# Optimization experiments

Hardware: AMD Instinct MI355X
Metric: run time of the kernel (lower is better)

## Reference

```python
"""Hybrid parallel-branch backbone block for a flow-matching generator over latent tokens.

Each layer: adaLN-modulated pre-RMSNorm -> ONE combined input projection whose columns feed three
parallel token mixers (A: FNet 2-D Fourier mixing, B: multi-head latent attention with decoupled
2-D axial rotary key and QK-norm, C: Conformer convolution module), each widened with a SiLU gate
path, projected to D_MODEL, merged by per-channel sigmoid gates (Griffin-style), then ONE output
projection and an adaLN gate on the residual. Context tokens (un-noised prefix) share all layer
weights, are modulated by c_ctx, and read only context; latent tokens read context + latent.

Inputs : x (BATCH, SEQ, D_MODEL), c (BATCH, D_MODEL), ctx (BATCH, CTX_LEN, D_MODEL), c_ctx (D_MODEL,),
         per-layer parameters stacked along a leading DEPTH axis.
Output : latent stream (BATCH, SEQ, D_MODEL).
"""
import jax, jax.numpy as jnp
from jax import lax

D_MODEL = 4096
BATCH = 2
SEQ = 8192
DEPTH = 2

GRID_W = 64
CTX_LEN = 256
F_DIM = 1024
N_HEADS = 16
Q_LORA = 768
KV_LORA = 512
QK_NOPE = 128
QK_ROPE = 64
V_DIM = 128
QK_DIM = QK_NOPE + QK_ROPE
MLA_DIM = N_HEADS * V_DIM
ROPE_BASE = 10000.0
Q_BLOCK = 128
C_DIM = 1024
CONV_W = 31
N_BRANCH = 3
EPS = 1e-6

OFF_F = 0
OFF_F_GATE = OFF_F + F_DIM
OFF_Q = OFF_F_GATE + F_DIM
OFF_KV = OFF_Q + Q_LORA
OFF_KROPE = OFF_KV + KV_LORA
OFF_M_GATE = OFF_KROPE + QK_ROPE
OFF_GLU = OFF_M_GATE + MLA_DIM
OFF_C_GATE = OFF_GLU + 2 * C_DIM
OFF_MERGE = OFF_C_GATE + C_DIM
N_IN = OFF_MERGE + N_BRANCH * D_MODEL


def rms_norm(x, g):
    xf = x.astype(jnp.float32)
    y = xf * lax.rsqrt(jnp.mean(xf * xf, axis=-1, keepdims=True) + EPS)
    return (y * g.astype(jnp.float32)).astype(x.dtype)


def layer_norm(x, g, b):
    xf = x.astype(jnp.float32)
    mu = jnp.mean(xf, axis=-1, keepdims=True)
    d = xf - mu
    var = jnp.mean(d * d, axis=-1, keepdims=True)
    return (d * lax.rsqrt(var + EPS) * g.astype(jnp.float32) + b.astype(jnp.float32)).astype(x.dtype)


def rope_half(x, pos):
    half = x.shape[-1] // 2
    inv = ROPE_BASE ** (-jnp.arange(half, dtype=jnp.float32) / half)
    ang = pos.astype(jnp.float32)[:, None] * inv[None, :]
    cos = jnp.cos(ang)[:, None, :].astype(x.dtype)
    sin = jnp.sin(ang)[:, None, :].astype(x.dtype)
    x1, x2 = x[..., :half], x[..., half:]
    return jnp.concatenate([x1 * cos - x2 * sin, x1 * sin + x2 * cos], axis=-1)


def axial_rope(x, rows, cols):
    h = x.shape[-1] // 2
    return jnp.concatenate([rope_half(x[..., :h], rows), rope_half(x[..., h:], cols)], axis=-1)


def mla_queries(cq, q_a_norm, w_uq, q_norm, rows, cols):
    b, s, _ = cq.shape
    q = (rms_norm(cq, q_a_norm) @ w_uq).reshape(b, s, N_HEADS, QK_DIM)
    q = rms_norm(q, q_norm)
    if rows is None:
        return q
    return jnp.concatenate([q[..., :QK_NOPE], axial_rope(q[..., QK_NOPE:], rows, cols)], axis=-1)


def mla_keys_values(ckv, k_rope, kv_a_norm, w_ukv, k_norm, rows, cols):
    b, s, _ = ckv.shape
    kv = (rms_norm(ckv, kv_a_norm) @ w_ukv).reshape(b, s, N_HEADS, QK_NOPE + V_DIM)
    k_nope, v = kv[..., :QK_NOPE], kv[..., QK_NOPE:]
    k_r = jnp.broadcast_to(k_rope[:, :, None, :], (b, s, N_HEADS, QK_ROPE))
    k = rms_norm(jnp.concatenate([k_nope, k_r], axis=-1), k_norm)
    if rows is not None:
        k = jnp.concatenate([k[..., :QK_NOPE], axial_rope(k[..., QK_NOPE:], rows, cols)], axis=-1)
    return k, v


def attend(q, k, v):
    s = jnp.einsum('bqhd,bkhd->bhqk', q, k).astype(jnp.float32) * (QK_DIM ** -0.5)
    p = jax.nn.softmax(s, axis=-1).astype(v.dtype)
    return jnp.einsum('bhqk,bkhd->bqhd', p, v)


def blocked_attend(q, k, v):
    b, s, h, dh = q.shape
    nb = s // Q_BLOCK
    qb = q.reshape(b, nb, Q_BLOCK, h, dh).transpose(1, 0, 2, 3, 4)
    ob = lax.map(lambda blk: attend(blk, k, v), qb)
    return ob.transpose(1, 0, 2, 3, 4).reshape(b, s, h * V_DIM)


def fourier_mix(u, w_fnet):
    z = jnp.fft.fft2(u.astype(jnp.float32), axes=(1, 2), norm='ortho').real.astype(u.dtype)
    return z @ w_fnet


def conformer_conv(glu_in, conv_w, conv_b, cln_g, cln_b, w_pw2):
    a, g = jnp.split(glu_in, 2, axis=-1)
    u = a * jax.nn.sigmoid(g)
    u = lax.conv_general_dilated(u, conv_w[:, None, :], window_strides=(1,),
                                 padding=((CONV_W // 2, CONV_W // 2),),
                                 dimension_numbers=('NWC', 'WIO', 'NWC'),
                                 feature_group_count=C_DIM) + conv_b
    u = jax.nn.silu(layer_norm(u, cln_g, cln_b))
    return u @ w_pw2


def mix_and_merge(z, attn, w_fnet, conv_w, conv_b, cln_g, cln_b, w_pw2, w_br_f, w_br_m, w_br_c, w_out):
    y_f = fourier_mix(z[..., OFF_F:OFF_F_GATE], w_fnet) * jax.nn.silu(z[..., OFF_F_GATE:OFF_Q])
    y_m = attn * jax.nn.silu(z[..., OFF_M_GATE:OFF_GLU])
    y_c = conformer_conv(z[..., OFF_GLU:OFF_C_GATE], conv_w, conv_b, cln_g, cln_b, w_pw2) \
        * jax.nn.silu(z[..., OFF_C_GATE:OFF_MERGE])
    g_f, g_m, g_c = jnp.split(jax.nn.sigmoid(z[..., OFF_MERGE:]), N_BRANCH, axis=-1)
    merged = g_f * (y_f @ w_br_f) + g_m * (y_m @ w_br_m) + g_c * (y_c @ w_br_c)
    return merged @ w_out


def setup_inputs(seed: int = 0) -> dict:
    key = jax.random.key(seed)
    ks = jax.random.split(key, 24)
    L, D = DEPTH, D_MODEL
    nrm = lambda k, shape, scale: jax.random.normal(k, shape, dtype=jnp.float32) * scale
    gain = lambda k, shape: 1.0 + 0.05 * jax.random.normal(k, shape, dtype=jnp.float32)
    return {
        'x': nrm(ks[0], (BATCH, SEQ, D), 1.0),
        'c': nrm(ks[1], (BATCH, D), 1.0),
        'ctx': nrm(ks[2], (BATCH, CTX_LEN, D), 1.0),
        'c_ctx': nrm(ks[3], (D,), 1.0),
        'norm_g': gain(ks[4], (L, D)),
        'w_ada': nrm(ks[5], (L, D, 3 * D), 0.5 * D ** -0.5),
        'b_ada': nrm(ks[6], (L, 3 * D), 0.02),
        'w_in': nrm(ks[7], (L, D, N_IN), D ** -0.5),
        'q_a_norm': gain(ks[8], (L, Q_LORA)),
        'w_uq': nrm(ks[9], (L, Q_LORA, N_HEADS * QK_DIM), Q_LORA ** -0.5),
        'kv_a_norm': gain(ks[10], (L, KV_LORA)),
        'w_ukv': nrm(ks[11], (L, KV_LORA, N_HEADS * (QK_NOPE + V_DIM)), KV_LORA ** -0.5),
        'q_norm': gain(ks[12], (L, QK_DIM)),
        'k_norm': gain(ks[13], (L, QK_DIM)),
        'w_fnet': nrm(ks[14], (L, F_DIM, F_DIM), F_DIM ** -0.5),
        'conv_w': nrm(ks[15], (L, CONV_W, C_DIM), CONV_W ** -0.5),
        'conv_b': nrm(ks[16], (L, C_DIM), 0.02),
        'cln_g': gain(ks[17], (L, C_DIM)),
        'cln_b': nrm(ks[18], (L, C_DIM), 0.02),
        'w_pw2': nrm(ks[19], (L, C_DIM, C_DIM), C_DIM ** -0.5),
        'w_br_f': nrm(ks[20], (L, F_DIM, D), F_DIM ** -0.5),
        'w_br_m': nrm(ks[21], (L, MLA_DIM, D), MLA_DIM ** -0.5),
        'w_br_c': nrm(ks[22], (L, C_DIM, D), C_DIM ** -0.5),
        'w_out': nrm(ks[23], (L, D, D), D ** -0.5),
    }


def reference(x, c, ctx, c_ctx, norm_g, w_ada, b_ada, w_in, q_a_norm, w_uq, kv_a_norm, w_ukv,
              q_norm, k_norm, w_fnet, conv_w, conv_b, cln_g, cln_b, w_pw2, w_br_f, w_br_m,
              w_br_c, w_out):
    b, n_tok, _ = x.shape
    n_ctx = ctx.shape[1]
    n_rows = n_tok // GRID_W
    rows = jnp.repeat(jnp.arange(n_rows, dtype=jnp.int32), GRID_W)
    cols = jnp.tile(jnp.arange(GRID_W, dtype=jnp.int32), n_rows)
    xl, xc = x, ctx
    for l in range(DEPTH):
        last = l == DEPTH - 1
        shift_l, scale_l, gate_l = jnp.split(jax.nn.silu(c) @ w_ada[l] + b_ada[l], 3, axis=-1)
        n_mod_c = 2 if last else 3
        mod_c = jax.nn.silu(c_ctx) @ w_ada[l][:, :n_mod_c * D_MODEL] + b_ada[l][:n_mod_c * D_MODEL]
        shift_c, scale_c = mod_c[:D_MODEL], mod_c[D_MODEL:2 * D_MODEL]
        hl = rms_norm(xl, norm_g[l]) * (1 + scale_l[:, None, :]) + shift_l[:, None, :]
        hc = rms_norm(xc, norm_g[l]) * (1 + scale_c) + shift_c
        zl = hl @ w_in[l]
        if last:
            zkv_c = hc @ w_in[l][:, OFF_KV:OFF_M_GATE]
        else:
            zc = hc @ w_in[l]
            zkv_c = zc[..., OFF_KV:OFF_M_GATE]
        kc, vc = mla_keys_values(zkv_c[..., :KV_LORA], zkv_c[..., KV_LORA:], kv_a_norm[l],
                                 w_ukv[l], k_norm[l], None, None)
        kl, vl = mla_keys_values(zl[..., OFF_KV:OFF_KROPE], zl[..., OFF_KROPE:OFF_M_GATE],
                                 kv_a_norm[l], w_ukv[l], k_norm[l], rows, cols)
        ql = mla_queries(zl[..., OFF_Q:OFF_KV], q_a_norm[l], w_uq[l], q_norm[l], rows, cols)
        ol = blocked_attend(ql, jnp.concatenate([kc, kl], axis=1), jnp.concatenate([vc, vl], axis=1))
        branch_w = (w_fnet[l], conv_w[l], conv_b[l], cln_g[l], cln_b[l], w_pw2[l],
                    w_br_f[l], w_br_m[l], w_br_c[l], w_out[l])
        new_xl = xl + gate_l[:, None, :] * mix_and_merge(zl, ol, *branch_w)
        if not last:
            qc = mla_queries(zc[..., OFF_Q:OFF_KV], q_a_norm[l], w_uq[l], q_norm[l], None, None)
            oc = attend(qc, kc, vc).reshape(b, n_ctx, MLA_DIM)
            xc = xc + mod_c[2 * D_MODEL:] * mix_and_merge(zc, oc, *branch_w)
        xl = new_xl
    return xl
```

## Files before the change

### kernel.hip

```cpp
#include <hip/hip_runtime.h>
#include <cstdio>
#include <cstdint>

#ifndef MK_PER_PHASE
#define MK_PER_PHASE 0
#endif

#define DUP_P0 1
#define DUP_B 1
#define DUP_F 1
#define DUP_EW 1
#define DUP_GS 1
#define ATT_DMA 1

#define LAS __attribute__((address_space(3)))
#define GAS __attribute__((address_space(1)))
typedef unsigned short bf16_t;
typedef short bf16x8 __attribute__((ext_vector_type(8)));
typedef short s16x4 __attribute__((ext_vector_type(4)));
typedef float f32x4 __attribute__((ext_vector_type(4)));
typedef float f32x2 __attribute__((ext_vector_type(2)));
typedef float f32x16 __attribute__((ext_vector_type(16)));
typedef unsigned u32x4 __attribute__((ext_vector_type(4)));
typedef unsigned u32x2 __attribute__((ext_vector_type(2)));
// ... 24 lines not shown
constexpr size_t WS_SIN = WS_COS + 32 * MiB;
constexpr size_t WS_W = WS_SIN + 32 * MiB;
constexpr size_t LW_IN = 0, LW_UQ = LW_IN + size_t(NZ) * DM * 2, LW_UKV = LW_UQ + size_t(3072) * 768 * 2, LW_FN = LW_UKV + size_t(4096) * 512 * 2,
                 LW_PW2 = LW_FN + size_t(1024) * 1024 * 2, LW_BR = LW_PW2 + size_t(1024) * 1024 * 2, LW_OUT = LW_BR + size_t(4096) * 4096 * 2,
                 LAYER_W = LW_OUT + size_t(4096) * 4096 * 2;
constexpr size_t WS_H = WS_W + 2 * LAYER_W;
constexpr size_t WS_Z = WS_H + size_t(MROWS) * DM * 2;
constexpr size_t WS_NCQ = WS_Z + size_t(MROWS) * NZ * 2;
constexpr size_t WS_NCKV = WS_NCQ + size_t(MROWS) * 768 * 2;
constexpr size_t WS_EO = WS_NCKV + size_t(MROWS) * 512 * 2;
constexpr size_t WS_CU = WS_EO + size_t(16384) * 1024 * 2;
constexpr size_t WS_QR = WS_CU + size_t(MROWS) * 1024 * 2;
constexpr size_t WS_KVR = WS_QR + size_t(MROWS) * 3072 * 2;
constexpr size_t WS_KN = WS_KVR + size_t(MROWS) * 4096 * 2;
constexpr size_t WS_Y = WS_KN + size_t(MROWS) * 3072 * 2;
constexpr size_t WS_ECOS = WS_Y + size_t(MROWS) * 4096 * 2;
constexpr size_t WS_TCT = WS_ECOS + size_t(2048) * 16384 * 2;
constexpr size_t WS_G12 = WS_TCT + size_t(2048) * 512 * 2;
constexpr size_t WS_ZF = WS_G12 + size_t(16384) * 1024 * 4;
constexpr size_t WS_MRG = WS_ZF + size_t(MROWS) * 1024 * 2;
constexpr size_t WS_XC1 = WS_MRG + size_t(MROWS) * 4096 * 2;
constexpr size_t WS_END = WS_XC1 + size_t(512) * 4096 * 4;

constexpr int CW_TMO = 0, CW_BAR = 4096;

constexpr int RING_BYTES = 131072, LDSCTL_OFF = RING_BYTES, MISC_OFF = LDSCTL_OFF + 320, LDS_BYTES = 147456;

__device__ __forceinline__ float bf_lo(unsigned w) { return __uint_as_float(w << 16); }
__device__ __forceinline__ float bf_hi(unsigned w) { return __uint_as_float(w & 0xffff0000u); }
__device__ __forceinline__ float bf2f(bf16_t b) { return __uint_as_float(((unsigned)b) << 16); }
__device__ __forceinline__ unsigned cvt_pk_bf16(float lo, float hi) { unsigned r; asm volatile("v_cvt_pk_bf16_f32 %0, %1, %2" : "=v"(r) : "v"(lo), "v"(hi)); return r; }
__device__ __forceinline__ bf16_t f2bf(float f) { return (bf16_t)(cvt_pk_bf16(f, 0.f) & 0xffffu); }
__device__ __forceinline__ float sigmoidf_(float x) { return __builtin_amdgcn_rcpf(1.0f + __builtin_amdgcn_exp2f(-1.4426950408889634f * x)); }
__device__ __forceinline__ float wave_sum(float v) {
#pragma unroll
    for (int o = 1; o < 64; o <<= 1) v += __shfl_xor(v, o);
    return v;
}
__device__ __forceinline__ int tid_fresh() { int t = threadIdx.x; asm volatile("" : "+v"(t)); return t; }
__device__ __forceinline__ void unpack8(const u32x4 w, float (&f)[8]) { f[0] = bf_lo(w.x); f[1] = bf_hi(w.x); f[2] = bf_lo(w.y); f[3] = bf_hi(w.y); f[4] = bf_lo(w.z); f[5] = bf_hi(w.z); f[6] = bf_lo(w.w); f[7] = bf_hi(w.w); }
__device__ __forceinline__ u32x4 pack8(const float (&f)[8]) { u32x4 w; w.x = cvt_pk_bf16(f[0], f[1]); w.y = cvt_pk_bf16(f[2], f[3]); w.z = cvt_pk_bf16(f[4], f[5]); w.w = cvt_pk_bf16(f[6], f[7]); return w; }
#define LDS_WAIT() asm volatile("s_waitcnt lgkmcnt(0)" ::: "memory")
#define VM_WAIT() asm volatile("s_waitcnt vmcnt(0)" ::: "memory")

namespace pg8 {
constexpr int BM = 256, BK = 64, HALF = 128, HTB = HALF * BK * 2, STAGE_BYTES = 8 * HTB, NXCD = 8, WGM = 8;
__host__ __device__ __forceinline__ int lds_byte(int r, int c) { const int st = (r >> 4) * 2 + (c >> 5), rr = r & 15, cc = c & 31, ob = rr * 64 + cc * 2; return st * 1024 + (ob ^ (((ob >> 9) & 1) << 5)); }
__host__ __device__ __forceinline__ void stage_rc(int b, int& R, int& C) { const int st = b / 1024, sb = b % 1024, swz = sb ^ (((sb >> 9) & 1) << 5); R = (st >> 1) * 16 + swz / 64; C = (st & 1) * 32 + (swz % 64) / 2; }
__host__ __device__ __forceinline__ int perm32(int rho) { const int n = rho >> 4, i = rho & 15; return 8 * (i >> 2) + 4 * n + (i & 3); }

struct Unit { const char* A; const char* B; int nt; int r0, c0; int aux; };

__device__ __forceinline__ bool order_tile(int i, int G, int c, int nM, int nN, int& pm, int& pn) {
    const int nwg = nM * nN; const long L = (long)i * G + c; if (L >= nwg) return false;
    int wgid = (int)L; { const int q = nwg / NXCD, r = nwg % NXCD, xcd = wgid % NXCD, off = wgid / NXCD; wgid = (xcd < r ? xcd * (q + 1) : r * (q + 1) + (xcd - r) * q) + off; }
    const int nig = WGM * nN, gid = wgid / nig, fm = gid * WGM, gsz = (nM - fm) < WGM ? (nM - fm) : WGM;
    pm = fm + ((wgid % nig) % gsz); pn = (wgid % nig) / gsz; return true;
}

template <class Epi, class Sched, bool ALIGN_EPI = true, bool SP2 = true>
__device__ __forceinline__ void gemm_phase(LAS unsigned char* lds, const Sched& S, const Epi& E, const int lda, const int ldb) {
    const int tid = tid_fresh(), wid = __builtin_amdgcn_readfirstlane(tid >> 6), lane = tid & 63, wr = wid >> 2, wc = wid & 3, fr = lane & 15, fq = lane >> 4;
    unsigned voffA[2], voffB[2];
#pragma unroll
    for (int i = 0; i < 2; ++i) { int R, C; stage_rc(tid * 16 + i * 8192, R, C); const int Rb = Epi::PERM ? ((R & ~31) + perm32(R & 31)) : R;
        voffA[i] = (unsigned)(R * lda + C) * 2u; voffB[i] = (unsigned)(Rb * ldb + C) * 2u; }
    const size_t kstep = (size_t)(BK * 2);
    const size_t hstepA = (size_t)HALF * lda * 2, hstepB = (size_t)HALF * ldb * 2;
    const unsigned ldsw = (unsigned)wid * 1024u;
// ... 567 lines not shown
#undef RESC
}

constexpr int DMA_KRING = 0, DMA_VRING = 3 * SHM_K, DMA_WS = 3 * SHM_K + 3 * SHM_V, SHM_ATTN_DMA = DMA_WS + NW * 64 * 4;
__device__ __forceinline__ void qkt12(f32x16& p0, f32x16& p1, const char* Ks, const bf16x8 (&qr)[12], const int (&kb)[4]) {
  p0 = f32x16{}; p1 = f32x16{};
#define KLD(d, half) (*reinterpret_cast<const bf16x8*>(Ks + kb[(d) & 3] + ((d) >> 2) * 128 + (half) * (32 * 384)))
  bf16x8 c0 = KLD(0, 0), c1 = KLD(0, 1);
#pragma unroll
  for (int d0 = 0; d0 < 12; ++d0) {
    bf16x8 n0 = c0, n1 = c1;
    if (d0 < 11) { n0 = KLD(d0 + 1, 0); n1 = KLD(d0 + 1, 1); }
    __builtin_amdgcn_sched_group_barrier(0x100, 2, 0);
    p0 = __builtin_amdgcn_mfma_f32_32x32x16_bf16(c0, qr[d0], p0, 0, 0, 0);
    p1 = __builtin_amdgcn_mfma_f32_32x32x16_bf16(c1, qr[d0], p1, 0, 0, 0);
    __builtin_amdgcn_sched_group_barrier(0x008, 2, 0);
    c0 = n0; c1 = n1; }
#undef KLD
}
__device__ __forceinline__ void attn_unit_dma(const bf16_t* __restrict__ Qb, const bf16_t* __restrict__ Kh, const bf16_t* __restrict__ Vh, int seq, char* lds, LAS unsigned char* ldsl,
                                              const bf16_t* __restrict__ gate, bf16_t* __restrict__ Yo, const float* __restrict__ gq, const float* __restrict__ rope, int tok0) {
  const int tid = tid_fresh(), wid = __builtin_amdgcn_readfirstlane(tid >> 6), lane = tid & 63, r32 = lane & 31, hi = lane >> 5;
  float* li_l = (float*)(lds + DMA_WS) + wid * 64;
  float l_reg = 0; f32x16 o[4] = {}; bf16x8 qr[12];
  const bf16_t* Qw = Qb + (long)(wid * QBLK + r32) * LDQ + hi * 8;
#pragma unroll
  for (int d0 = 0; d0 < 12; ++d0) qr[d0] = *reinterpret_cast<const bf16x8*>(Qw + d0 * 16);
  {
    float ss = 0.f;
#pragma unroll
    for (int d0 = 0; d0 < 12; ++d0) { const u32x4 w = *reinterpret_cast<const u32x4*>(&qr[d0]); float f[8]; f[0] = bf_lo(w.x); f[1] = bf_hi(w.x); f[2] = bf_lo(w.y); f[3] = bf_hi(w.y); f[4] = bf_lo(w.z); f[5] = bf_hi(w.z); f[6] = bf_lo(w.w); f[7] = bf_hi(w.w);
#pragma unroll
      for (int e = 0; e < 8; ++e) ss += f[e] * f[e]; }
    ss += __shfl_xor(ss, 32);
    const float rstd = rsqrtf(ss * (1.0f / DQK) + EPS) * (SCALE * 1.4426950408889634f);
#pragma unroll
    for (int d0 = 0; d0 < 8; ++d0) { const u32x4 w = *reinterpret_cast<const u32x4*>(&qr[d0]); float f[8]; f[0] = bf_lo(w.x); f[1] = bf_hi(w.x); f[2] = bf_lo(w.y); f[3] = bf_hi(w.y); f[4] = bf_lo(w.z); f[5] = bf_hi(w.z); f[6] = bf_lo(w.w); f[7] = bf_hi(w.w);
      const f32x4 g0 = *(const f32x4*)(gq + d0 * 16 + hi * 8), g1 = *(const f32x4*)(gq + d0 * 16 + hi * 8 + 4);
      u32x4 o; o.x = cvt_pk_bf16(f[0] * rstd * g0[0], f[1] * rstd * g0[1]); o.y = cvt_pk_bf16(f[2] * rstd * g0[2], f[3] * rstd * g0[3]); o.z = cvt_pk_bf16(f[4] * rstd * g1[0], f[5] * rstd * g1[1]); o.w = cvt_pk_bf16(f[6] * rstd * g1[2], f[7] * rstd * g1[3]);
      qr[d0] = *reinterpret_cast<const bf16x8*>(&o); }
    const int t = tok0 + wid * QBLK + r32;
#pragma unroll
    for (int ax = 0; ax < 2; ++ax) {
      const int pos = tok0 < 0 ? 0 : (ax == 0 ? (t >> 6) : (t & 63));
      const u32x4 w1 = *reinterpret_cast<const u32x4*>(&qr[8 + 2 * ax]), w2 = *reinterpret_cast<const u32x4*>(&qr[9 + 2 * ax]);
      float x1[8], x2[8]; x1[0] = bf_lo(w1.x); x1[1] = bf_hi(w1.x); x1[2] = bf_lo(w1.y); x1[3] = bf_hi(w1.y); x1[4] = bf_lo(w1.z); x1[5] = bf_hi(w1.z); x1[6] = bf_lo(w1.w); x1[7] = bf_hi(w1.w);
      x2[0] = bf_lo(w2.x); x2[1] = bf_hi(w2.x); x2[2] = bf_lo(w2.y); x2[3] = bf_hi(w2.y); x2[4] = bf_lo(w2.z); x2[5] = bf_hi(w2.z); x2[6] = bf_lo(w2.w); x2[7] = bf_hi(w2.w);
      float o1[8], o2[8];
#pragma unroll
      for (int e = 0; e < 8; ++e) { const f32x2 cs = tok0 < 0 ? (f32x2){1.f, 0.f} : *(const f32x2*)(rope + ((size_t)pos * 16 + hi * 8 + e) * 2);
        const float y1 = x1[e] * rstd * gq[128 + 32 * ax + hi * 8 + e], y2 = x2[e] * rstd * gq[144 + 32 * ax + hi * 8 + e];
        o1[e] = y1 * cs.x - y2 * cs.y; o2[e] = y1 * cs.y + y2 * cs.x; }
      u32x4 a, b; a.x = cvt_pk_bf16(o1[0], o1[1]); a.y = cvt_pk_bf16(o1[2], o1[3]); a.z = cvt_pk_bf16(o1[4], o1[5]); a.w = cvt_pk_bf16(o1[6], o1[7]);
      b.x = cvt_pk_bf16(o2[0], o2[1]); b.y = cvt_pk_bf16(o2[2], o2[3]); b.z = cvt_pk_bf16(o2[4], o2[5]); b.w = cvt_pk_bf16(o2[6], o2[7]);
      qr[8 + 2 * ax] = *reinterpret_cast<const bf16x8*>(&a); qr[9 + 2 * ax] = *reinterpret_cast<const bf16x8*>(&b); }
  }
  int kb[4];
#pragma unroll
  for (int d = 0; d < 4; ++d) kb[d] = r32 * 384 + (((d * 2 + hi) ^ ((r32 >> 1) & 7)) << 4);
  unsigned kdo[3], vdo[2];
#pragma unroll
  for (int i = 0; i < 3; ++i) { const int byte = ((wid * 3 + i) * 64 + lane) * 16, row = byte / 384, off = byte - row * 384; kdo[i] = (unsigned)(row * (LDK * 2) + (off ^ (((row >> 1) & 7) << 4))); }
#pragma unroll
  for (int i = 0; i < 2; ++i) { const int P = (wid * 2 + i) * 64 + lane, sub = P >> 5, within = P & 31, kk = (sub >> 2) * 8 + (within >> 2), k = (kk & ~0xC) | ((kk & 4) << 1) | ((kk & 8) >> 1), c8 = (sub & 3) * 32 + (within & 3) * 8;
    vdo[i] = (unsigned)(k * (LDV * 2) + c8 * 2); }
  const int vb0 = (int)(uintptr_t)(lds + DMA_VRING) + v_rd_base(lane);
#define KDMA(t, slot) do { const char* g_ = (const char*)Kh + (size_t)(t) * (KVBLK * LDK * 2); _Pragma("unroll") for (int i_ = 0; i_ < 3; ++i_) \
    __builtin_amdgcn_global_load_lds((const unsigned*)(g_ + kdo[i_]), (LAS unsigned*)(ldsl + DMA_KRING + (slot) * SHM_K + (wid * 3 + i_) * 1024), 16, 0, 0); } while (0)
#define VDMA(t, slot) do { const char* g_ = (const char*)Vh + (size_t)(t) * (KVBLK * LDV * 2); _Pragma("unroll") for (int i_ = 0; i_ < 2; ++i_) \
    __builtin_amdgcn_global_load_lds((const unsigned*)(g_ + vdo[i_]), (LAS unsigned*)(ldsl + DMA_VRING + (slot) * SHM_V + (wid * 2 + i_) * 1024), 16, 0, 0); } while (0)
#define NEXT3(s) ((s) == 2 ? 0 : (s) + 1)
#define RESC(a) do { if (__any((a) < 1.f)) { _Pragma("unroll") for (int r = 0; r < 16; ++r) { const float ar_ = __shfl((a), crow(r, hi)); \
    _Pragma("unroll") for (int d = 0; d < 4; ++d) o[d][r] *= ar_; } } } while (0)
#define TOP(t, st) do { if ((t) + 2 < NT) asm volatile("s_waitcnt vmcnt(5)" ::: "memory"); else asm volatile("s_waitcnt vmcnt(0)" ::: "memory"); \
    __builtin_amdgcn_s_barrier(); asm volatile("" ::: "memory"); \
    if ((t) + 2 < NT) KDMA((t) + 2, NEXT3(NEXT3(st))); if ((t) + 1 < NT) VDMA((t) + 1, NEXT3(st)); } while (0)
  f32x16 pA0, pA1, pB0, pB1; bf16x8 pa0, pa1, pa2, pa3; const int NT = seq / KVBLK;
  KDMA(0, 0); VDMA(0, 0); KDMA(1, 1);
  int st = 0;
  TOP(0, st);
  qkt12(pA0, pA1, lds + DMA_KRING + st * SHM_K, qr, kb); partialSM_fix(pA0, pA1);
  for (int j = 1; j + 1 < NT; j += 2) {
    int sp = st; st = NEXT3(st);
    TOP(j, st);
    SBAR(); qkt12(pB0, pB1, lds + DMA_KRING + st * SHM_K, qr, kb);
    finishSM_fix(pA0, pA1, l_reg, pa0, pa1, pa2, pa3); SBAR();
    pv_d0(o, vb0 + sp * SHM_V, pa0, pa1, pa2, pa3); partialSM_fix(pB0, pB1);
    sp = st; st = NEXT3(st);
    TOP(j + 1, st);
    SBAR(); qkt12(pA0, pA1, lds + DMA_KRING + st * SHM_K, qr, kb);
    finishSM_fix(pB0, pB1, l_reg, pa0, pa1, pa2, pa3); SBAR();
    pv_d0(o, vb0 + sp * SHM_V, pa0, pa1, pa2, pa3); partialSM_fix(pA0, pA1);
  }
  { int sp = st; st = NEXT3(st);
    TOP(NT - 1, st);
    SBAR(); qkt12(pB0, pB1, lds + DMA_KRING + st * SHM_K, qr, kb);
    finishSM_fix(pA0, pA1, l_reg, pa0, pa1, pa2, pa3); SBAR();
    pv_d0(o, vb0 + sp * SHM_V, pa0, pa1, pa2, pa3); partialSM_fix(pB0, pB1);
    finishSM_fix(pB0, pB1, l_reg, pa0, pa1, pa2, pa3); SBAR();
    pv_d0(o, vb0 + st * SHM_V, pa0, pa1, pa2, pa3); }
  l_reg += __shfl_xor(l_reg, 32);
  if (hi == 0) li_l[r32] = l_reg; asm volatile("s_waitcnt vmcnt(0) lgkmcnt(0)" ::: "memory");
  __syncthreads();
  {
    constexpr int RS = 272;
    int tid_e = threadIdx.x; asm volatile("" : "+v"(tid_e));
    const int wid = tid_e >> 6, lane = tid_e & 63, r32 = lane & 31, hi = lane >> 5;
    char* Ost = lds + wid * (32 * RS);
#pragma unroll
    for (int r = 0; r < 16; ++r) { const int rw = crow(r, hi); const float rl = __builtin_amdgcn_rcpf(li_l[rw]);
#pragma unroll
      for (int d0 = 0; d0 < 4; ++d0) *(bf16_t*)(Ost + rw * RS + (d0 * 32 + r32) * 2) = f2bf(o[d0][r] * rl); }
    asm volatile("s_waitcnt lgkmcnt(0)" ::: "memory");
#pragma unroll
    for (int i = 0; i < 8; ++i) { const int q = lane + 64 * i, row = q >> 4, cc = q & 15; const long orow = wid * QBLK + row;
      const u32x4 ov = *(const u32x4*)(Ost + row * RS + cc * 16); const u32x4 gv = *(const u32x4*)(gate + orow * NZ + cc * 8);
      u32x4 w; w.x = cvt_pk_bf16(bf_lo(ov.x) * bf_lo(gv.x), bf_hi(ov.x) * bf_hi(gv.x)); w.y = cvt_pk_bf16(bf_lo(ov.y) * bf_lo(gv.y), bf_hi(ov.y) * bf_hi(gv.y));
      w.z = cvt_pk_bf16(bf_lo(ov.z) * bf_lo(gv.z), bf_hi(ov.z) * bf_hi(gv.z)); w.w = cvt_pk_bf16(bf_lo(ov.w) * bf_lo(gv.w), bf_hi(ov.w) * bf_hi(gv.w));
      *(u32x4*)(Yo + orow * 4096 + cc * 8) = w; }
  }
  __syncthreads();
#undef KDMA
#undef VDMA
#undef NEXT3
#undef RESC
#undef TOP
}
#undef KSWZ
}

#define XB_TMO      128
#define XB_XCNT(j)  (256  + 64 * (j))
#define XB_XSUB(j)  (1280 + 64 * (j))
#define XB_XGEN(j)  (2304 + 64 * (j))
// ... 232 lines not shown
#pragma unroll
            for (int hh = 0; hh < 2; ++hh) {
                asm volatile("" ::: "memory");
                const int col = (F.lane + 64 * hh) * 8;
                float x[8], y[8], p[8], q[8], ep[8], em[8], om[8], op[8];
                if (s == 0) { unpack8(*(const u32x4*)(U + col), x); unpack8(*(const u32x4*)(U + (size_t)4096 * NZ + col), y); unpack8(*(const u32x4*)(U + (size_t)2048 * NZ + col), p); unpack8(*(const u32x4*)(U + (size_t)6144 * NZ + col), q);
#pragma unroll
                    for (int j = 0; j < 8; ++j) { ep[j] = x[j]; em[j] = x[j]; om[j] = 0.f; op[j] = 0.f; v2a[hh * 8 + j] += (x[j] + y[j]) + (p[j] + q[j]); } }
                else { unpack8(*(const u32x4*)(U + (size_t)s * NZ + col), x); unpack8(*(const u32x4*)(U + (size_t)(SEQ - s) * NZ + col), y);
                    unpack8(*(const u32x4*)(U + (size_t)(4096 - s) * NZ + col), p); unpack8(*(const u32x4*)(U + (size_t)(4096 + s) * NZ + col), q);
#pragma unroll
                    for (int j = 0; j < 8; ++j) { const float es = x[j] + y[j], emr = p[j] + q[j], os = x[j] - y[j], omr = p[j] - q[j];
                        ep[j] = es + emr; em[j] = es - emr; om[j] = os - omr; op[j] = os + omr; v2a[hh * 8 + j] += sg * ep[j]; } }
                bf16_t* dst = EO + ((size_t)(b * 4) * 2048 + s) * 1024 + col;
                *(u32x4*)(dst) = pack8(ep); *(u32x4*)(dst + (size_t)2048 * 1024) = pack8(em); *(u32x4*)(dst + (size_t)2 * 2048 * 1024) = pack8(om); *(u32x4*)(dst + (size_t)3 * 2048 * 1024) = pack8(op);
            }
        }
#pragma unroll
        for (int hh = 0; hh < 2; ++hh)
#pragma unroll
            for (int j = 0; j < 8; ++j) red[F.wave * 1024 + (F.lane + 64 * hh) * 8 + j] = v2a[hh * 8 + j];
        __syncthreads();
        for (int c = F.tid; c < 1024; c += NTHR) { float sm = 0.f;
#pragma unroll
            for (int w = 0; w < 8; ++w) sm += red[w * 1024 + c];
            atomicAdd(V2 + b * 1024 + c, sm); }
        __syncthreads();
    }
}
__device__ __forceinline__ void phase_c3_conv(const Frame& F, int layer, bool with_ctx) {
    const bf16_t* Z = wsp<bf16_t>(F, WS_Z); bf16_t* CU = wsp<bf16_t>(F, WS_CU);
    const float* cw = F.in[15] + (size_t)layer * CONVW * CD; const float* cb = F.in[16] + (size_t)layer * CD;
    const float* lg = F.in[17] + (size_t)layer * CD; const float* lb = F.in[18] + (size_t)layer * CD;
    LAS float* red = (LAS float*)F.lds;
    const int c0 = F.tid * 2;
    float w0[CONVW], w1[CONVW];
#pragma unroll
    for (int j = 0; j < CONVW; ++j) { const f32x2 w = *(const f32x2*)(cw + (size_t)j * CD + c0); w0[j] = w.x; w1[j] = w.y; }
    const f32x2 bias = *(const f32x2*)(cb + c0), gam = *(const f32x2*)(lg + c0), bet = *(const f32x2*)(lb + c0);
    for (int un = F.bx; un < MROWS / 32; un += F.G) {
        const int m0 = un * 32, b = m0 / SB, p0 = m0 - b * SB; const bool isctx = p0 < CTX;
        if (isctx && !with_ctx) continue;
        const int seq_lo = b * SB + (isctx ? 0 : CTX), seq_hi = b * SB + (isctx ? CTX : SB);
        float a0[32], a1[32];
#pragma unroll
        for (int t = 0; t < 32; ++t) { a0[t] = bias.x; a1[t] = bias.y; }
#pragma unroll
        for (int i = 0; i < 62; ++i) {
            const int row = m0 - 15 + i; float u0 = 0.f, u1 = 0.f;
            if (row >= seq_lo && row < seq_hi) { const unsigned wa = *(const unsigned*)(Z + (size_t)row * NZ + ZC_GA + c0), wg = *(const unsigned*)(Z + (size_t)row * NZ + ZC_GG + c0);
                u0 = bf_lo(wa) * bf_lo(wg); u1 = bf_hi(wa) * bf_hi(wg); }
#pragma unroll
            for (int t = 0; t < 32; ++t) { const int j = i - t; if (j >= 0 && j < CONVW) { a0[t] = fmaf(w0[j], u0, a0[t]); a1[t] = fmaf(w1[j], u1, a1[t]); } }
        }
#pragma unroll
        for (int t = 0; t < 32; ++t) { const float s = wave_sum(a0[t] + a1[t]); if (F.lane == 0) red[t * 8 + F.wave] = s; }
        __syncthreads();
        if (F.tid < 32) { float s = 0.f;
#pragma unroll
            for (int w = 0; w < 8; ++w) s += red[F.tid * 8 + w];
            red[1024 + F.tid] = s * (1.0f / CD); }
        __syncthreads();
#pragma unroll
        for (int t = 0; t < 32; ++t) { const float mu = red[1024 + t]; a0[t] -= mu; a1[t] -= mu; }
        __syncthreads();
#pragma unroll
        for (int t = 0; t < 32; ++t) { const float s = wave_sum(a0[t] * a0[t] + a1[t] * a1[t]); if (F.lane == 0) red[t * 8 + F.wave] = s; }
        __syncthreads();
        if (F.tid < 32) { float s = 0.f;
#pragma unroll
            for (int w = 0; w < 8; ++w) s += red[F.tid * 8 + w];
            red[1024 + F.tid] = rsqrtf(s * (1.0f / CD) + EPS); }
        __syncthreads();
#pragma unroll
        for (int t = 0; t < 32; ++t) { const float rs = red[1024 + t];
            float y0 = a0[t] * rs * gam.x + bet.x, y1 = a1[t] * rs * gam.y + bet.y;
            y0 *= sigmoidf_(y0); y1 *= sigmoidf_(y1);
            *(unsigned*)(CU + (size_t)(m0 + t) * CD + c0) = cvt_pk_bf16(y0, y1); }
        __syncthreads();
    }
}
__device__ __forceinline__ void phase_d_specials(const Frame& F, int layer) {
    const bf16_t* Z = wsp<bf16_t>(F, WS_Z); const float* V2 = wsp<float>(F, WS_V2) + (size_t)layer * 2048; float* SPEC = wsp<float>(F, WS_SPEC);
    const bf16_t* CSW = wsp<bf16_t>(F, WS_ZF) + (size_t)layer * 2048 * 1024;
    for (int blk = F.bx; blk < 512; blk += F.G) {
        const int o = blk * 16 + (F.tid >> 5), tl = F.tid & 31;
        const int b = o >> 12, which = (o >> 10) & 3, n = o & 1023;
        const bf16_t* U = Z + ((size_t)b * SB + CTX) * NZ + ZC_F; const bf16_t* T = CSW + (size_t)((which == 3 ? 1024 : 0) + n) * 1024 + tl * 32;
        float sm = 0.f;
#pragma unroll
        for (int q = 0; q < 4; ++q) { float t[8], v[8]; unpack8(*(const u32x4*)(T + q * 8), t); const int c = tl * 32 + q * 8;
            if (which == 0) unpack8(*(const u32x4*)(U + (size_t)4096 * NZ + c), v);
            else if (which == 1) {
#pragma unroll
                for (int j = 0; j < 8; ++j) v[j] = V2[b * 1024 + c + j]; }
            else { float p[8], r[8]; unpack8(*(const u32x4*)(U + (size_t)2048 * NZ + c), p); unpack8(*(const u32x4*)(U + (size_t)6144 * NZ + c), r);
#pragma unroll
                for (int j = 0; j < 8; ++j) v[j] = which == 2 ? p[j] + r[j] : p[j] - r[j]; }
#pragma unroll
            for (int j = 0; j < 8; ++j) sm = fmaf(t[j], v[j], sm); }
#pragma unroll
        for (int off = 1; off < 32; off <<= 1) sm += __shfl_xor(sm, off);
        if (tl == 0) SPEC[o] = sm;
    }
}
__device__ __forceinline__ void phase_e_finalize(const Frame& F, int layer, bool q_ctx, bool q_too) {
    const int gw = F.vcu * NWAVES + F.wave, NGW = F.G * NWAVES;
    bf16_t* QR = wsp<bf16_t>(F, WS_QR); const bf16_t* KVR = wsp<bf16_t>(F, WS_KVR); bf16_t* KN = wsp<bf16_t>(F, WS_KN); const bf16_t* Z = wsp<bf16_t>(F, WS_Z);
    const float* ROPE = wsp<float>(F, WS_ROPE);
    const float* gq = F.in[12] + (size_t)layer * DQK; const float* gk = F.in[13] + (size_t)layer * DQK;
    const int h = F.lane >> 2, j4 = F.lane & 3;
    const int c1 = (j4 & 1) + 4 * (j4 >> 1), c2 = c1 + 2;
    for (int m = gw; m < MROWS; m += NGW) {
        const int b = m / SB, p = m - b * SB; const bool isctx = p < CTX; const int t = p - CTX;
        const int pos = (j4 < 2) ? (t >> 6) : (t & 63);
        float cs[8], sn[8];
        if (!isctx) {
#pragma unroll
            for (int i = 0; i < 8; ++i) { const f32x2 r = *(const f32x2*)(ROPE + ((size_t)pos * 16 + (j4 & 1) * 8 + i) * 2); cs[i] = r.x; sn[i] = r.y; } }
        else {
#pragma unroll
            for (int i = 0; i < 8; ++i) { cs[i] = 1.f; sn[i] = 0.f; } }
#pragma unroll
        for (int qk = 0; qk < 2; ++qk) {
            if (qk == 0 && (!q_too || (isctx && !q_ctx))) continue;
            const float* gn = qk == 0 ? gq : gk;
            float x[4][8], r1[8], r2[8];
            if (qk == 0) { const bf16_t* src = QR + (size_t)m * 3072 + h * DQK;
#pragma unroll
                for (int cc = 0; cc < 4; ++cc) unpack8(*(const u32x4*)(src + (4 * j4 + cc) * 8), x[cc]);
                unpack8(*(const u32x4*)(src + DNOPE + c1 * 8), r1); unpack8(*(const u32x4*)(src + DNOPE + c2 * 8), r2); }
            else { const bf16_t* src = KVR + (size_t)m * 4096 + h * 256; const bf16_t* rs = Z + (size_t)m * NZ + ZC_KR;
#pragma unroll
                for (int cc = 0; cc < 4; ++cc) unpack8(*(const u32x4*)(src + (4 * j4 + cc) * 8), x[cc]);
                unpack8(*(const u32x4*)(rs + c1 * 8), r1); unpack8(*(const u32x4*)(rs + c2 * 8), r2); }
            float ss = 0.f;
#pragma unroll
            for (int cc = 0; cc < 4; ++cc)
#pragma unroll
                for (int i = 0; i < 8; ++i) ss += x[cc][i] * x[cc][i];
#pragma unroll
            for (int i = 0; i < 8; ++i) ss += r1[i] * r1[i] + r2[i] * r2[i];
            ss += __shfl_xor(ss, 1); ss += __shfl_xor(ss, 2);
            const float rstd = rsqrtf(ss * (1.0f / DQK) + EPS);
            bf16_t* dst = (qk == 0 ? QR : KN) + (size_t)m * 3072 + h * DQK;
#pragma unroll
            for (int cc = 0; cc < 4; ++cc) {
#pragma unroll
                for (int i = 0; i < 8; ++i) x[cc][i] *= rstd * gn[(4 * j4 + cc) * 8 + i];
                *(u32x4*)(dst + (4 * j4 + cc) * 8) = pack8(x[cc]); }
            float o1[8], o2[8];
#pragma unroll
            for (int i = 0; i < 8; ++i) { const float y1 = r1[i] * rstd * gn[DNOPE + c1 * 8 + i], y2 = r2[i] * rstd * gn[DNOPE + c2 * 8 + i];
                o1[i] = y1 * cs[i] - y2 * sn[i]; o2[i] = y1 * sn[i] + y2 * cs[i]; }
            *(u32x4*)(dst + DNOPE + c1 * 8) = pack8(o1); *(u32x4*)(dst + DNOPE + c2 * 8) = pack8(o2);
        }
    }
}
__device__ __forceinline__ void phase_g_combine(const Frame& F) {
    const size_t gt = (size_t)F.vcu * NTHR + F.tid, NGT = (size_t)F.G * NTHR;
    const float* G12 = wsp<float>(F, WS_G12); const float* SPEC = wsp<float>(F, WS_SPEC); bf16_t* Y = wsp<bf16_t>(F, WS_Y); const bf16_t* Z = wsp<bf16_t>(F, WS_Z);
    const float sc = 0.00034526698300124393f;
    for (size_t i = gt; i < (size_t)2 * 2048 * 128; i += NGT) {
        const int b = (int)(i >> 18), kp = (int)(i >> 7) & 2047, m0 = ((int)i & 127) * 8; const float sg = (kp & 1) ? -1.f : 1.f;
        const float* g = G12 + ((size_t)(b * 4) * 2048 + kp) * 1024 + m0; const size_t js = (size_t)2048 * 1024;
        const float* sp = SPEC + (size_t)(b * 4) * 1024 + m0;
        float e0[8], e1[8], o0[8], o1[8];
#pragma unroll
        for (int hh = 0; hh < 2; ++hh) { const f32x4 g1e = *(const f32x4*)(g + 4 * hh), g1o = *(const f32x4*)(g + js + 4 * hh), g2e = *(const f32x4*)(g + 2 * js + 4 * hh), g2o = *(const f32x4*)(g + 3 * js + 4 * hh);
            const f32x4 E4 = *(const f32x4*)(sp + 4 * hh), E2 = *(const f32x4*)(sp + 2048 + 4 * hh), O2 = *(const f32x4*)(sp + 3072 + 4 * hh);
#pragma unroll
            for (int j = 0; j < 4; ++j) { const float a1 = g1e[j] + sg * E2[j] + E4[j], a2 = g2e[j]; e0[hh * 4 + j] = (a1 - a2) * sc; e1[hh * 4 + j] = (a1 + a2) * sc;
                const float b1 = g1o[j] - E4[j], b2v = g2o[j] + sg * O2[j]; o0[hh * 4 + j] = (b1 - b2v) * sc; o1[hh * 4 + j] = (b1 + b2v) * sc; } }
        const size_t row0 = (size_t)b * SB + CTX; const int k = 2 * kp;
#define YF_STORE(krow, arr) do { const size_t r_ = row0 + (size_t)(krow); float g_[8], o_[8]; unpack8(*(const u32x4*)(Z + r_ * NZ + ZC_FG + m0), g_); \
            _Pragma("unroll") for (int j = 0; j < 8; ++j) o_[j] = (arr)[j] * g_[j]; *(u32x4*)(Y + r_ * 4096 + m0) = pack8(o_); } while (0)
        YF_STORE(k, e0); YF_STORE(k + 1, o0); YF_STORE(SEQ - k - 1, o1);
        if (kp >= 1) YF_STORE(SEQ - k, e1);
        else { const float* zp = SPEC + (size_t)(b * 4 + 1) * 1024 + m0; float z[8];
#pragma unroll
            for (int j = 0; j < 8; ++j) z[j] = zp[j] * sc;
            YF_STORE(4096, z); }
#undef YF_STORE
    }
}

__device__ __forceinline__ bool att_needs_fallback(const float* gq, const float* gk, int lane) {
    float a = fmaxf(fmaxf(fabsf(gq[lane]), fabsf(gq[64 + lane])), fabsf(gq[128 + lane])), b2 = fmaxf(fmaxf(fabsf(gk[lane]), fabsf(gk[64 + lane])), fabsf(gk[128 + lane]));
#pragma unroll
    for (int o_ = 1; o_ < 64; o_ <<= 1) { a = fmaxf(a, __shfl_xor(a, o_)); b2 = fmaxf(b2, __shfl_xor(b2, o_)); }
    const float bound = (192.0f * a * b2) * (att::SCALE * 1.4426950408889634f);
    return !(bound <= 100.0f);
}
constexpr int NPH = 1 + 10 * NL;
__global__ void __launch_bounds__(NTHR, 2) fwd_kernel(Args args) {
    extern __shared__ __attribute__((aligned(16))) unsigned char lds_raw[];
    Frame F;
    F.lds = (LAS unsigned char*)lds_raw; F.ldsg = (char*)lds_raw;
    F.tid = threadIdx.x; F.lane = F.tid & 63; F.wave = __builtin_amdgcn_readfirstlane(F.tid >> 6);
    F.G = gridDim.x; F.bx = blockIdx.x; F.vcu = (F.G % 8 == 0) ? (F.bx % 8) * (F.G / 8) + F.bx / 8 : F.bx;
    F.in = args.in; F.out = args.out; F.ws = args.ws;
    volatile LAS unsigned* MISC = (volatile LAS unsigned*)(F.lds + MISC_OFF);
    for (int u = F.tid; u < (LDS_BYTES - LDSCTL_OFF) / 4; u += NTHR) ((LAS unsigned*)(F.lds + LDSCTL_OFF))[u] = 0u;
    __syncthreads();
    unsigned* barw = (unsigned*)(F.ws + WS_CTL) + CW_BAR;
    XcdBarrier bar; bar.bar = barw; bar.x = 0; bar.st = nullptr;
#if !MK_PER_PHASE
    bar = xcd_barrier_post(barw, MISC + 8);
#define GRID_BAR() xcd_barrier(bar)
#else
    (void)MISC;
#define GRID_BAR() do { } while (0)
#endif
    const int lo = args.ph_lo, hi = args.ph_hi;
#define IN(k) (lo <= (k) && (k) < hi)
#define REFRESH() do { F.tid = tid_fresh(); F.lane = F.tid & 63; F.wave = __builtin_amdgcn_readfirstlane(F.tid >> 6); { unsigned char* w_ = F.ws; asm volatile("" : "+s"(w_)); F.ws = w_; } \
    { int g_ = F.G, b_ = F.bx, v_ = F.vcu; asm volatile("" : "+s"(g_), "+s"(b_), "+s"(v_)); F.G = g_; F.bx = b_; F.vcu = v_; G = g_; bx = b_; wsb = (const char*)F.ws; } } while (0)
#ifdef ONLY_J
#define INJ(j) ((j) == ONLY_J && IN(P + (j)))
#define IN0 (ONLY_J == -1 && IN(0))
#else
#define INJ(j) IN(P + (j))
#define IN0 IN(0)
// ... 127 lines not shown
```

Baseline: 11.14 ms.

## Restructure conformer depthwise conv as sliding FMA chain and use lane swizzle reductions

The depthwise conv in the conformer phase now uses a shift-register FMA chain over 31 taps with software-pipelined loads, instead of a 62x32 predicated accumulation into 64 registers per thread. Results are staged in LDS, and the LayerNorm+SiLU is done per row by one wave with vectorized loads, removing the block-wide multi-barrier reductions. Separately, shfl_xor-based wave reductions are replaced with ds_swizzle and permlane32_swap intrinsics to cut LDS-permute latency. This adds LDS footprint (32 rows x 1024 floats) and relies on gfx950-specific permlane32_swap.

```diff
diff --git a/kernel.hip b/kernel.hip
--- a/kernel.hip
+++ b/kernel.hip
@@ -80,9 +80,13 @@
 __device__ __forceinline__ unsigned cvt_pk_bf16(float lo, float hi) { unsigned r; asm volatile("v_cvt_pk_bf16_f32 %0, %1, %2" : "=v"(r) : "v"(lo), "v"(hi)); return r; }
 __device__ __forceinline__ bf16_t f2bf(float f) { return (bf16_t)(cvt_pk_bf16(f, 0.f) & 0xffffu); }
 __device__ __forceinline__ float sigmoidf_(float x) { return __builtin_amdgcn_rcpf(1.0f + __builtin_amdgcn_exp2f(-1.4426950408889634f * x)); }
+template <int O> __device__ __forceinline__ float lane_xor(float v) {
+    if constexpr (O == 32) { auto rr = __builtin_amdgcn_permlane32_swap(__float_as_uint(v), __float_as_uint(v), false, false); return __uint_as_float(threadIdx.x & 32 ? rr[0] : rr[1]); }
+    else return __uint_as_float((unsigned)__builtin_amdgcn_ds_swizzle((int)__float_as_uint(v), (O << 10) | 0x1F));
+}
 __device__ __forceinline__ float wave_sum(float v) {
-#pragma unroll
-    for (int o = 1; o < 64; o <<= 1) v += __shfl_xor(v, o);
+    v += lane_xor<1>(v); v += lane_xor<2>(v); v += lane_xor<4>(v); v += lane_xor<8>(v); v += lane_xor<16>(v);
+    { auto rr = __builtin_amdgcn_permlane32_swap(__float_as_uint(v), __float_as_uint(v), false, false); v = __uint_as_float(rr[0]) + __uint_as_float(rr[1]); }
     return v;
 }
 __device__ __forceinline__ int tid_fresh() { int t = threadIdx.x; asm volatile("" : "+v"(t)); return t; }
@@ -716,7 +720,7 @@
     for (int d0 = 0; d0 < 12; ++d0) { const u32x4 w = *reinterpret_cast<const u32x4*>(&qr[d0]); float f[8]; f[0] = bf_lo(w.x); f[1] = bf_hi(w.x); f[2] = bf_lo(w.y); f[3] = bf_hi(w.y); f[4] = bf_lo(w.z); f[5] = bf_hi(w.z); f[6] = bf_lo(w.w); f[7] = bf_hi(w.w);
 #pragma unroll
       for (int e = 0; e < 8; ++e) ss += f[e] * f[e]; }
-    ss += __shfl_xor(ss, 32);
+    { auto rr_ = __builtin_amdgcn_permlane32_swap(__float_as_uint(ss), __float_as_uint(ss), false, false); ss = __uint_as_float(rr_[0]) + __uint_as_float(rr_[1]); }
     const float rstd = rsqrtf(ss * (1.0f / DQK) + EPS) * (SCALE * 1.4426950408889634f);
 #pragma unroll
     for (int d0 = 0; d0 < 8; ++d0) { const u32x4 w = *reinterpret_cast<const u32x4*>(&qr[d0]); float f[8]; f[0] = bf_lo(w.x); f[1] = bf_hi(w.x); f[2] = bf_lo(w.y); f[3] = bf_hi(w.y); f[4] = bf_lo(w.z); f[5] = bf_hi(w.z); f[6] = bf_lo(w.w); f[7] = bf_hi(w.w);
@@ -783,7 +787,7 @@
     pv_d0(o, vb0 + sp * SHM_V, pa0, pa1, pa2, pa3); partialSM_fix(pB0, pB1);
     finishSM_fix(pB0, pB1, l_reg, pa0, pa1, pa2, pa3); SBAR();
     pv_d0(o, vb0 + st * SHM_V, pa0, pa1, pa2, pa3); }
-  l_reg += __shfl_xor(l_reg, 32);
+  { auto rr_ = __builtin_amdgcn_permlane32_swap(__float_as_uint(l_reg), __float_as_uint(l_reg), false, false); l_reg = __uint_as_float(rr_[0]) + __uint_as_float(rr_[1]); }
   if (hi == 0) li_l[r32] = l_reg; asm volatile("s_waitcnt vmcnt(0) lgkmcnt(0)" ::: "memory");
   __syncthreads();
   {
@@ -1082,51 +1086,56 @@
     const bf16_t* Z = wsp<bf16_t>(F, WS_Z); bf16_t* CU = wsp<bf16_t>(F, WS_CU);
     const float* cw = F.in[15] + (size_t)layer * CONVW * CD; const float* cb = F.in[16] + (size_t)layer * CD;
     const float* lg = F.in[17] + (size_t)layer * CD; const float* lb = F.in[18] + (size_t)layer * CD;
-    LAS float* red = (LAS float*)F.lds;
+    LAS float* OUT = (LAS float*)F.lds;
     const int c0 = F.tid * 2;
     float w0[CONVW], w1[CONVW];
 #pragma unroll
     for (int j = 0; j < CONVW; ++j) { const f32x2 w = *(const f32x2*)(cw + (size_t)j * CD + c0); w0[j] = w.x; w1[j] = w.y; }
-    const f32x2 bias = *(const f32x2*)(cb + c0), gam = *(const f32x2*)(lg + c0), bet = *(const f32x2*)(lb + c0);
+    const f32x2 bias = *(const f32x2*)(cb + c0);
     for (int un = F.bx; un < MROWS / 32; un += F.G) {
         const int m0 = un * 32, b = m0 / SB, p0 = m0 - b * SB; const bool isctx = p0 < CTX;
         if (isctx && !with_ctx) continue;
         const int seq_lo = b * SB + (isctx ? 0 : CTX), seq_hi = b * SB + (isctx ? CTX : SB);
-        float a0[32], a1[32];
-#pragma unroll
-        for (int t = 0; t < 32; ++t) { a0[t] = bias.x; a1[t] = bias.y; }
-#pragma unroll
-        for (int i = 0; i < 62; ++i) {
-            const int row = m0 - 15 + i; float u0 = 0.f, u1 = 0.f;
-            if (row >= seq_lo && row < seq_hi) { const unsigned wa = *(const unsigned*)(Z + (size_t)row * NZ + ZC_GA + c0), wg = *(const unsigned*)(Z + (size_t)row * NZ + ZC_GG + c0);
-                u0 = bf_lo(wa) * bf_lo(wg); u1 = bf_hi(wa) * bf_hi(wg); }
-#pragma unroll
-            for (int t = 0; t < 32; ++t) { const int j = i - t; if (j >= 0 && j < CONVW) { a0[t] = fmaf(w0[j], u0, a0[t]); a1[t] = fmaf(w1[j], u1, a1[t]); } }
+        float S0[CONVW], S1[CONVW];
+#pragma unroll
+        for (int k = 0; k < CONVW; ++k) { S0[k] = 0.f; S1[k] = 0.f; }
+#define CV_LOAD(i, a, g) do { const int row_ = m0 - 15 + (i); if ((i) < 62 && row_ >= seq_lo && row_ < seq_hi) { (a) = *(const unsigned*)(Z + (size_t)row_ * NZ + ZC_GA + c0); (g) = *(const unsigned*)(Z + (size_t)row_ * NZ + ZC_GG + c0); } else { (a) = 0u; (g) = 0u; } } while (0)
+#define CV_STEP(i, a, g) do { const float u0_ = bf_lo(a) * bf_lo(g), u1_ = bf_hi(a) * bf_hi(g); \
+        _Pragma("unroll") for (int k = CONVW - 1; k >= 1; --k) { S0[k] = fmaf(w0[k], u0_, S0[k - 1]); S1[k] = fmaf(w1[k], u1_, S1[k - 1]); } \
+        S0[0] = w0[0] * u0_; S1[0] = w1[0] * u1_; \
+        if ((i) >= CONVW - 1 && (i) < 62) *(LAS f32x2*)(OUT + ((i) - (CONVW - 1)) * CD + c0) = (f32x2){S0[CONVW - 1] + bias.x, S1[CONVW - 1] + bias.y}; } while (0)
+        unsigned qa0, qa1, qa2, qa3, qg0, qg1, qg2, qg3;
+        CV_LOAD(0, qa0, qg0); CV_LOAD(1, qa1, qg1); CV_LOAD(2, qa2, qg2); CV_LOAD(3, qa3, qg3);
+#pragma unroll 1
+        for (int i0 = 0; i0 < 64; i0 += 4) {
+            unsigned na0, na1, na2, na3, ng0, ng1, ng2, ng3;
+            CV_LOAD(i0 + 4, na0, ng0); CV_LOAD(i0 + 5, na1, ng1); CV_LOAD(i0 + 6, na2, ng2); CV_LOAD(i0 + 7, na3, ng3);
+            CV_STEP(i0, qa0, qg0); CV_STEP(i0 + 1, qa1, qg1); CV_STEP(i0 + 2, qa2, qg2); CV_STEP(i0 + 3, qa3, qg3);
+            qa0 = na0; qa1 = na1; qa2 = na2; qa3 = na3; qg0 = ng0; qg1 = ng1; qg2 = ng2; qg3 = ng3;
         }
-#pragma unroll
-        for (int t = 0; t < 32; ++t) { const float s = wave_sum(a0[t] + a1[t]); if (F.lane == 0) red[t * 8 + F.wave] = s; }
+#undef CV_LOAD
+#undef CV_STEP
         __syncthreads();
-        if (F.tid < 32) { float s = 0.f;
-#pragma unroll
-            for (int w = 0; w < 8; ++w) s += red[F.tid * 8 + w];
-            red[1024 + F.tid] = s * (1.0f / CD); }
-        __syncthreads();
-#pragma unroll
-        for (int t = 0; t < 32; ++t) { const float mu = red[1024 + t]; a0[t] -= mu; a1[t] -= mu; }
-        __syncthreads();
-#pragma unroll
-        for (int t = 0; t < 32; ++t) { const float s = wave_sum(a0[t] * a0[t] + a1[t] * a1[t]); if (F.lane == 0) red[t * 8 + F.wave] = s; }
-        __syncthreads();
-        if (F.tid < 32) { float s = 0.f;
-#pragma unroll
-            for (int w = 0; w < 8; ++w) s += red[F.tid * 8 + w];
-            red[1024 + F.tid] = rsqrtf(s * (1.0f / CD) + EPS); }
-        __syncthreads();
-#pragma unroll
-        for (int t = 0; t < 32; ++t) { const float rs = red[1024 + t];
-            float y0 = a0[t] * rs * gam.x + bet.x, y1 = a1[t] * rs * gam.y + bet.y;
-            y0 *= sigmoidf_(y0); y1 *= sigmoidf_(y1);
-            *(unsigned*)(CU + (size_t)(m0 + t) * CD + c0) = cvt_pk_bf16(y0, y1); }
+        {
+            f32x4 gam[4], bet[4];
+#pragma unroll
+            for (int r = 0; r < 4; ++r) { gam[r] = *(const f32x4*)(lg + F.lane * 4 + 256 * r); bet[r] = *(const f32x4*)(lb + F.lane * 4 + 256 * r); }
+#pragma unroll 1
+            for (int q = 0; q < 4; ++q) { const int tt = F.wave * 4 + q;
+                f32x4 x[4]; float sm = 0.f;
+#pragma unroll
+                for (int r = 0; r < 4; ++r) { x[r] = *(const LAS f32x4*)(OUT + tt * CD + F.lane * 4 + 256 * r); sm += (x[r].x + x[r].y) + (x[r].z + x[r].w); }
+                const float mu = wave_sum(sm) * (1.0f / CD); float sq = 0.f;
+#pragma unroll
+                for (int r = 0; r < 4; ++r) { x[r] = x[r] - mu; sq += (x[r].x * x[r].x + x[r].y * x[r].y) + (x[r].z * x[r].z + x[r].w * x[r].w); }
+                const float rs = rsqrtf(wave_sum(sq) * (1.0f / CD) + EPS);
+#pragma unroll
+                for (int r = 0; r < 4; ++r) { f32x4 y = x[r] * rs * gam[r] + bet[r];
+                    y.x *= sigmoidf_(y.x); y.y *= sigmoidf_(y.y); y.z *= sigmoidf_(y.z); y.w *= sigmoidf_(y.w);
+                    u32x2 w; w.x = cvt_pk_bf16(y.x, y.y); w.y = cvt_pk_bf16(y.z, y.w);
+                    *(u32x2*)(CU + (size_t)(m0 + tt) * CD + F.lane * 4 + 256 * r) = w; }
+            }
+        }
         __syncthreads();
     }
 }
@@ -1149,8 +1158,7 @@
                 for (int j = 0; j < 8; ++j) v[j] = which == 2 ? p[j] + r[j] : p[j] - r[j]; }
 #pragma unroll
             for (int j = 0; j < 8; ++j) sm = fmaf(t[j], v[j], sm); }
-#pragma unroll
-        for (int off = 1; off < 32; off <<= 1) sm += __shfl_xor(sm, off);
+        sm += lane_xor<1>(sm); sm += lane_xor<2>(sm); sm += lane_xor<4>(sm); sm += lane_xor<8>(sm); sm += lane_xor<16>(sm);
         if (tl == 0) SPEC[o] = sm;
     }
 }
@@ -1191,7 +1199,7 @@
                 for (int i = 0; i < 8; ++i) ss += x[cc][i] * x[cc][i];
 #pragma unroll
             for (int i = 0; i < 8; ++i) ss += r1[i] * r1[i] + r2[i] * r2[i];
-            ss += __shfl_xor(ss, 1); ss += __shfl_xor(ss, 2);
+            ss += lane_xor<1>(ss); ss += lane_xor<2>(ss);
             const float rstd = rsqrtf(ss * (1.0f / DQK) + EPS);
             bf16_t* dst = (qk == 0 ? QR : KN) + (size_t)m * 3072 + h * DQK;
 #pragma unroll
@@ -1237,8 +1245,8 @@
 
 __device__ __forceinline__ bool att_needs_fallback(const float* gq, const float* gk, int lane) {
     float a = fmaxf(fmaxf(fabsf(gq[lane]), fabsf(gq[64 + lane])), fabsf(gq[128 + lane])), b2 = fmaxf(fmaxf(fabsf(gk[lane]), fabsf(gk[64 + lane])), fabsf(gk[128 + lane]));
-#pragma unroll
-    for (int o_ = 1; o_ < 64; o_ <<= 1) { a = fmaxf(a, __shfl_xor(a, o_)); b2 = fmaxf(b2, __shfl_xor(b2, o_)); }
+    a = fmaxf(a, lane_xor<1>(a)); a = fmaxf(a, lane_xor<2>(a)); a = fmaxf(a, lane_xor<4>(a)); a = fmaxf(a, lane_xor<8>(a)); a = fmaxf(a, lane_xor<16>(a)); a = fmaxf(a, lane_xor<32>(a));
+    b2 = fmaxf(b2, lane_xor<1>(b2)); b2 = fmaxf(b2, lane_xor<2>(b2)); b2 = fmaxf(b2, lane_xor<4>(b2)); b2 = fmaxf(b2, lane_xor<8>(b2)); b2 = fmaxf(b2, lane_xor<16>(b2)); b2 = fmaxf(b2, lane_xor<32>(b2));
     const float bound = (192.0f * a * b2) * (att::SCALE * 1.4426950408889634f);
     return !(bound <= 100.0f);
 }
```

Result: faster. 10.86 ms (-2.5%).
